# Kernel tuning notes

Hardware: AMD Instinct MI355X
Metric: run time of the kernel (lower is better)

Reference implementation:

```python
"""One inference step of a hybrid streaming encoder trunk (DEPTH layers), run for two request groups that share the same weights.

Layer: x += W_o( g_A * P_A(HGRN2(h)) + g_B * P_B(FoX(h)) ), h = RMSNorm(x); then x += W2 relu(W1 RMSNorm(x))^2.
All token-mixer inputs and both branch gates come from ONE combined input projection of h.
Both mixers are per-frame causal, which is stricter than the chunk-causal requirement.
The HGRN2 recurrence runs in blocks of CHUNK frames, and each frame still reads only state from frames at or before itself.
Forgetting attention is swept in 128-query blocks over the prompt.

Inputs:
  x_prompt        (BATCH, SEQ, D_MODEL)       first SEQ frames of BATCH new streams (positions 0..SEQ-1)
  x_sample        (DEC_BATCH, DEC_SEQ, D_MODEL) next frames of DEC_BATCH running streams (positions PAST_LEN..)
  cache_fox_k     (DEPTH, DEC_BATCH, PAST_LEN, H_B, DH_B)  cached FoX keys
  cache_fox_v     (DEPTH, DEC_BATCH, PAST_LEN, H_B, DH_B)  cached FoX values
  cache_fox_logf  (DEPTH, DEC_BATCH, PAST_LEN, H_B)        cached per-row, per-head log forget values
  state_hgrn      (DEPTH, DEC_BATCH, H_A, DK_A, DV_A)      HGRN2 recurrent state
  weights (see setup_inputs)

Returns the tuple
  (y_prompt   (BATCH, SEQ, D_MODEL),
   y_sample   (DEC_BATCH, DEC_SEQ, D_MODEL),
   new_k_p    (DEPTH, BATCH, SEQ, H_B, DH_B),
   new_v_p    (DEPTH, BATCH, SEQ, H_B, DH_B),
   new_lf_p   (DEPTH, BATCH, SEQ, H_B),
   new_S_p    (DEPTH, BATCH, H_A, DK_A, DV_A),
   new_k_s    (DEPTH, DEC_BATCH, DEC_SEQ, H_B, DH_B),
   new_v_s    (DEPTH, DEC_BATCH, DEC_SEQ, H_B, DH_B),
   new_lf_s   (DEPTH, DEC_BATCH, DEC_SEQ, H_B),
   new_S_s    (DEPTH, DEC_BATCH, H_A, DK_A, DV_A))
"""
import jax, jax.numpy as jnp
from jax import lax
import numpy as np

D_MODEL = 2048
BATCH = 2
SEQ = 4096
DEPTH = 1
DEC_BATCH = 32
DEC_SEQ = 32
PAST_LEN = 4096

CHUNK = 64
Q_BLOCK = 128
H_A = 8
DK_A = 128
DV_A = 128
W_A = H_A * DK_A
WV_A = H_A * DV_A
H_B = 8
DH_B = 128
W_B = H_B * DH_B
D_FF = 4 * D_MODEL
N_BRANCH = 2
EPS = 1e-6
FOX_FORGET_BIAS = 2.0
IN_SIZES = (W_A, W_A, WV_A, WV_A, W_B, W_B, W_B, H_B, N_BRANCH * D_MODEL)
N_IN = W_A * 2 + WV_A * 2 + W_B * 3 + H_B + N_BRANCH * D_MODEL


def _in_splits():
    return [int(v) for v in np.cumsum(IN_SIZES)[:-1]]


def rmsnorm(x, g):
    xf = x.astype(jnp.float32)
    y = xf * lax.rsqrt(jnp.mean(xf * xf, axis=-1, keepdims=True) + EPS)
    return (y * g.astype(jnp.float32)).astype(x.dtype)


def _gla_block(S, blk):
    q, k, v, lf = blk
    C = q.shape[1]
    b = jnp.cumsum(lf, axis=1)
    causal = jnp.tril(jnp.ones((C, C), dtype=bool))
    diff = b[:, :, None] - b[:, None, :]
    decay = jnp.exp(jnp.where(causal[None, :, :, None, None], diff, -jnp.inf))
    attn = jnp.einsum('bthd,bshd,btshd->bths', q, k, decay)
    o = (jnp.einsum('bthd,bhde->bthe', q * jnp.exp(b), S)
         + jnp.einsum('bths,bshe->bthe', attn, v))
    b_end = b[:, -1]
    S_new = (jnp.exp(b_end)[..., None] * S
             + jnp.einsum('bshd,bshe->bhde', k * jnp.exp(b_end[:, None] - b), v))
    return S_new, o


def hgrn2_mix(S0, q, k, v, lf):
    B, L = q.shape[0], q.shape[1]
    if L <= CHUNK:
        return _gla_block(S0, (q, k, v, lf))
    n = L // CHUNK
    def blocks(a):
        return jnp.moveaxis(a.reshape((B, n, CHUNK) + a.shape[2:]), 1, 0)
    S_new, o = lax.scan(_gla_block, S0, (blocks(q), blocks(k), blocks(v), blocks(lf)))
    o = jnp.moveaxis(o, 0, 1).reshape((B, L) + o.shape[3:])
    return S_new, o


def fox_attend(q, cq, qpos, k, v, ck, kpos):
    s = jnp.einsum('bthd,bshd->bhts', q, k).astype(jnp.float32) * (DH_B ** -0.5)
    s = s + jnp.moveaxis(cq, 2, 1)[..., None] - jnp.moveaxis(ck, 2, 1)[:, :, None, :]
    mask = kpos[None, :] <= qpos[:, None]
    p = jax.nn.softmax(jnp.where(mask[None, None], s, -jnp.inf), axis=-1)
    return jnp.einsum('bhts,bshd->bthd', p.astype(v.dtype), v)


def fox_prompt(q, k, v, lf):
    B, L = q.shape[0], q.shape[1]
    c = jnp.cumsum(lf, axis=1)
    pos = jnp.arange(L)
    nb = L // Q_BLOCK
    qb = jnp.moveaxis(q.reshape(B, nb, Q_BLOCK, H_B, DH_B), 1, 0)
    cb = jnp.moveaxis(c.reshape(B, nb, Q_BLOCK, H_B), 1, 0)
    pb = pos.reshape(nb, Q_BLOCK)
    o = lax.map(lambda a: fox_attend(a[0], a[1], a[2], k, v, c, pos), (qb, cb, pb))
    return jnp.moveaxis(o, 0, 1).reshape(B, L, H_B, DH_B)


def fox_sample(q, k, v, lf, ck, cv, clf):
    P = ck.shape[1]
    T = q.shape[1]
    k_all = jnp.concatenate([ck, k], axis=1)
    v_all = jnp.concatenate([cv, v], axis=1)
    c_all = jnp.cumsum(jnp.concatenate([clf.astype(jnp.float32), lf], axis=1), axis=1)
    kpos = jnp.arange(P + T)
    return fox_attend(q, c_all[:, P:], P + jnp.arange(T), k_all, v_all, c_all, kpos)


def _layer(x, S0, past, norm1, w_in, b_fox_f, lb, gnorm_a, w_pa, w_pb, w_o, norm2, w1, w2):
    B, L, _ = x.shape
    h = rmsnorm(x, norm1)
    proj = h @ w_in
    a_q, a_f, a_i, a_g, b_q, b_k, b_v, b_fl, gate = jnp.split(proj, _in_splits(), axis=-1)
    fa = lb + (1.0 - lb) * jax.nn.sigmoid(a_f.astype(jnp.float32))
    lf_a = jnp.log(fa).reshape(B, L, H_A, DK_A)
    qa = jax.nn.silu(a_q).reshape(B, L, H_A, DK_A)
    ka = (1.0 - fa).reshape(B, L, H_A, DK_A)
    va = a_i.reshape(B, L, H_A, DV_A)
    S_new, oa = hgrn2_mix(S0, qa, ka, va, lf_a)
    oa = rmsnorm(oa, gnorm_a) * jax.nn.silu(a_g.astype(jnp.float32)).reshape(B, L, H_A, DV_A)
    oa = oa.reshape(B, L, WV_A).astype(x.dtype)
    qb = b_q.reshape(B, L, H_B, DH_B)
    kb = b_k.reshape(B, L, H_B, DH_B)
    vb = b_v.reshape(B, L, H_B, DH_B)
    lf_b = jax.nn.log_sigmoid(b_fl.astype(jnp.float32) + b_fox_f.astype(jnp.float32))
    if past is None:
        ob = fox_prompt(qb, kb, vb, lf_b)
    else:
        ob = fox_sample(qb, kb, vb, lf_b, past[0], past[1], past[2])
    ob = ob.reshape(B, L, W_B).astype(x.dtype)
    g = jax.nn.sigmoid(gate.astype(jnp.float32)).astype(x.dtype)
    g_a, g_b = jnp.split(g, 2, axis=-1)
    merged = g_a * (oa @ w_pa) + g_b * (ob @ w_pb)
    x = x + merged @ w_o
    u = jnp.square(jax.nn.relu(rmsnorm(x, norm2) @ w1))
    x = x + u @ w2
    return x, S_new, kb, vb, lf_b


def setup_inputs(seed: int = 0) -> dict:
    key = jax.random.key(seed)
    ks = jax.random.split(key, 20)
    f32 = jnp.float32
    def nrm(k, shape, scale):
        return jax.random.normal(k, shape, f32) * scale
    return {
        'x_prompt': nrm(ks[0], (BATCH, SEQ, D_MODEL), 1.0),
        'x_sample': nrm(ks[1], (DEC_BATCH, DEC_SEQ, D_MODEL), 1.0),
        'cache_fox_k': nrm(ks[2], (DEPTH, DEC_BATCH, PAST_LEN, H_B, DH_B), 1.0),
        'cache_fox_v': nrm(ks[3], (DEPTH, DEC_BATCH, PAST_LEN, H_B, DH_B), 1.0),
        'cache_fox_logf': jax.nn.log_sigmoid(nrm(ks[4], (DEPTH, DEC_BATCH, PAST_LEN, H_B), 1.0) + FOX_FORGET_BIAS),
        'state_hgrn': nrm(ks[5], (DEPTH, DEC_BATCH, H_A, DK_A, DV_A), 0.5),
        'norm1': 1.0 + nrm(ks[6], (DEPTH, D_MODEL), 0.01),
        'w_in': nrm(ks[7], (DEPTH, D_MODEL, N_IN), D_MODEL ** -0.5),
        'b_fox_f': FOX_FORGET_BIAS + nrm(ks[8], (DEPTH, H_B), 0.1),
        'lb_logits': nrm(ks[9], (DEPTH + 1, W_A), 0.1),
        'gnorm_a': 1.0 + nrm(ks[10], (DEPTH, DV_A), 0.01),
        'w_pa': nrm(ks[11], (DEPTH, WV_A, D_MODEL), WV_A ** -0.5),
        'w_pb': nrm(ks[12], (DEPTH, W_B, D_MODEL), W_B ** -0.5),
        'w_o': nrm(ks[13], (DEPTH, D_MODEL, D_MODEL), D_MODEL ** -0.5),
        'norm2': 1.0 + nrm(ks[14], (DEPTH, D_MODEL), 0.01),
        'w1': nrm(ks[15], (DEPTH, D_MODEL, D_FF), D_MODEL ** -0.5),
        'w2': nrm(ks[16], (DEPTH, D_FF, D_MODEL), D_FF ** -0.5),
        'norm_f': 1.0 + nrm(ks[17], (D_MODEL,), 0.01),
    }


def reference(x_prompt, x_sample, cache_fox_k, cache_fox_v, cache_fox_logf, state_hgrn,
              norm1, w_in, b_fox_f, lb_logits, gnorm_a, w_pa, w_pb, w_o, norm2, w1, w2, norm_f):
    lower = jnp.cumsum(jax.nn.softmax(lb_logits.astype(jnp.float32), axis=0), axis=0)
    xp, xs = x_prompt, x_sample
    kp_l, vp_l, lfp_l, Sp_l, ks_l, vs_l, lfs_l, Ss_l = [], [], [], [], [], [], [], []
    for l in range(DEPTH):
        wts = (norm1[l], w_in[l], b_fox_f[l], lower[l], gnorm_a[l], w_pa[l], w_pb[l],
               w_o[l], norm2[l], w1[l], w2[l])
        S0 = jnp.zeros((xp.shape[0], H_A, DK_A, DV_A), jnp.float32)
        xp, Sp, kp, vp, lfp = _layer(xp, S0, None, *wts)
        xs, Ss, ks, vs, lfs = _layer(xs, state_hgrn[l],
                                     (cache_fox_k[l], cache_fox_v[l], cache_fox_logf[l]), *wts)
        kp_l.append(kp); vp_l.append(vp); lfp_l.append(lfp); Sp_l.append(Sp)
        ks_l.append(ks); vs_l.append(vs); lfs_l.append(lfs); Ss_l.append(Ss)
    y_prompt = rmsnorm(xp, norm_f)
    y_sample = rmsnorm(xs, norm_f)
    return (y_prompt, y_sample,
            jnp.stack(kp_l), jnp.stack(vp_l), jnp.stack(lfp_l), jnp.stack(Sp_l),
            jnp.stack(ks_l), jnp.stack(vs_l), jnp.stack(lfs_l), jnp.stack(Ss_l))
```

## Files before the change

kernel.hip:

```cpp
#include <hip/hip_runtime.h>
#include <cstdio>
#include <cstdint>

constexpr int D_MODEL = 2048, SEQ = 4096, NB_P = 2, NB_S = 32, T_S = 32, PAST = 4096;
constexpr int MP = NB_P * SEQ;
constexpr int MS = NB_S * T_S;
constexpr int MROWS = MP + MS;
constexpr int NH = 8, DH = 128, W1K = 1024;
constexpr int D_FF = 8192;
constexpr int N_IN = 11272;
constexpr int N_INP = 11264;
constexpr int COL_FL = 7168;
constexpr int CHK = 32;
constexpr int NCH = SEQ / CHK;
constexpr int NU_P = NB_P * NH * NCH;
constexpr int NU_S = NB_S * NH;
constexpr int NU = NU_P + NU_S;
constexpr int SKV_S = PAST + T_S;
constexpr float EPS = 1e-6f;
constexpr float LOG2E = 1.4426950408889634f;
constexpr float QSCALE = 0.08838834764831845f * LOG2E;

#define GAS __attribute__((address_space(1)))
#define LAS __attribute__((address_space(3)))
// ... 52 lines not shown
constexpr size_t WS_CTL = 0, CTL_ZERO_BYTES = 1 * MiB;
constexpr size_t WS_WIN = 2 * MiB;
constexpr size_t WS_WP = 46 * MiB;
constexpr size_t WS_WO = 54 * MiB;
constexpr size_t WS_W1 = 62 * MiB;
constexpr size_t WS_W2 = 94 * MiB;
constexpr size_t WS_H = 126 * MiB;
constexpr size_t WS_QA = 162 * MiB, WS_VA = 180 * MiB, WS_GA = 198 * MiB, WS_QB = 216 * MiB, WS_KB = 234 * MiB, WS_VB = 252 * MiB;
constexpr size_t WS_LFA = 270 * MiB;
constexpr size_t WS_G = 306 * MiB;
constexpr size_t WS_LFB = 378 * MiB;
constexpr size_t WS_LB = 379 * MiB;
constexpr size_t WS_C2P = 380 * MiB;
constexpr size_t WS_C2S = 381 * MiB;
constexpr size_t WS_QN = 379 * MiB + 65536;
constexpr size_t WS_DEC = 386 * MiB;
constexpr size_t WS_DS = 388 * MiB;
constexpr size_t WS_SP = 532 * MiB;
constexpr size_t WS_OAB = 596 * MiB;
constexpr size_t WS_T1 = 632 * MiB;
constexpr size_t WS_MG = 704 * MiB;
constexpr size_t WS_X1 = 740 * MiB;
constexpr size_t WS_U = 812 * MiB;
constexpr size_t WS_END = 956 * MiB;
constexpr int CW_BAR = 4096;
constexpr int CW_KMAX = 16384;
constexpr size_t OUT_Y = 0, OUT_KP = (size_t)MROWS * 2048, OUT_VP = OUT_KP + (size_t)MP * 1024, OUT_LFP = OUT_VP + (size_t)MP * 1024, OUT_SP = OUT_LFP + (size_t)MP * 8,
                 OUT_KS = OUT_SP + (size_t)NB_P * NH * 128 * 128, OUT_VS = OUT_KS + (size_t)MS * 1024, OUT_LFS = OUT_VS + (size_t)MS * 1024, OUT_SS = OUT_LFS + (size_t)MS * 8,
                 OUT_END = OUT_SS + (size_t)NB_S * NH * 128 * 128;
constexpr int NWAVES = 8;
constexpr int RING_OFF = 0, RING_BYTES = 131072;
constexpr int LDSCTL_OFF = RING_BYTES, MISC_OFF = LDSCTL_OFF + 320;
constexpr int SCR_OFF = RING_BYTES + 1024;
constexpr int QIMG_OFF = SCR_OFF + 8192;
constexpr int LDS_BYTES = 163840;

#define RLX_AGENT __ATOMIC_RELAXED, __HIP_MEMORY_SCOPE_AGENT
namespace pg8 {
#define PG8_LAS __attribute__((address_space(3)))
typedef unsigned short bf16_t;
// ... 244 lines not shown
                    const int c = col0 + bj * HALF;
                    float v[8];
#pragma unroll
                    for (int e = 0; e < 4; ++e) { v[e] = acc[ai][bj][m][0][e]; v[4 + e] = acc[ai][bj][m][1][e]; }
                    if (MODE == 0) {
                        float g[8]; unpack8(*(const u32x4*)(G + (size_t)r * 4096 + c), g);
                        float* t = T1 + (size_t)r * 2048 + c;
                        *(f32x4*)t = (f32x4){v[0] * g[0], v[1] * g[1], v[2] * g[2], v[3] * g[3]}; *(f32x4*)(t + 4) = (f32x4){v[4] * g[4], v[5] * g[5], v[6] * g[6], v[7] * g[7]};
                    } else if (MODE == 1) {
                        float g[8]; unpack8(*(const u32x4*)(G + (size_t)r * 4096 + 2048 + c), g);
                        const float* t = T1 + (size_t)r * 2048 + c; const f32x4 t0 = *(const f32x4*)t, t1 = *(const f32x4*)(t + 4);
                        u32x4 w; w[0] = pk2(t0[0] + v[0] * g[0], t0[1] + v[1] * g[1]); w[1] = pk2(t0[2] + v[2] * g[2], t0[3] + v[3] * g[3]);
                        w[2] = pk2(t1[0] + v[4] * g[4], t1[1] + v[5] * g[5]); w[3] = pk2(t1[2] + v[6] * g[6], t1[3] + v[7] * g[7]);
                        *(u32x4*)(O + (size_t)r * 2048 + c) = w;
                    } else {
#pragma unroll
                        for (int e = 0; e < 8; ++e) { const float t = fmaxf(v[e], 0.f); v[e] = t * t; }
                        u32x4 w; w[0] = pk2(v[0], v[1]); w[1] = pk2(v[2], v[3]); w[2] = pk2(v[4], v[5]); w[3] = pk2(v[6], v[7]);
                        *(u32x4*)(O + (size_t)r * ld + c) = w;
                    }
                }
            }
    }
};

struct EpiMerge {
    static constexpr bool PERM = true, AFTER_DRAIN = false, MID = true;
    const bf16* G; bf16* MG; float* slab;
    DI int tmid(const Unit& u) const { return (u.ks < 0) ? (W1K / BK) : -1; }
    DI void mid(f32x4 (&acc)[2][2][4][2], const Unit& u0, int wr, int wc, int fr, int fq) const {
        Unit u = u0; asm volatile("" : "+s"(u.pm), "+s"(u.pn));
        { int ln; asm volatile("v_mbcnt_lo_u32_b32 %0, -1, 0\n\tv_mbcnt_hi_u32_b32 %0, -1, %0" : "=v"(ln)); fr = ln & 15; fq = ln >> 4; }
// ... 32 lines not shown
struct SplitOrder {
    StaticOrder full; int nN, KT, KS;
    __device__ __forceinline__ void init(int N, int K, int G, int c, int KS_) { full.init(MP, N, G, c); nN = N / BM; KT = K / BK; KS = KS_; }
    __device__ __forceinline__ bool next(int i, Unit& u) const {
        const int L = i * full.G + full.c, nsp = (MS / BM) * nN * KS;
        if (L >= full.nwg + nsp) return false;
        const bool isfull = L < full.nwg;
        int pmf, pnf; full.map(isfull ? L : 0, pmf, pnf);
        const int s = isfull ? 0 : L - full.nwg, ks = s % KS, tile = s / KS, ntk = KT / KS;
        u = Unit{isfull ? pmf : MP / BM + tile / nN, isfull ? pnf : tile % nN, isfull ? 0 : ks * ntk, isfull ? 0 : ntk, isfull ? -1 : ks};
        return true;
    }
    __device__ __forceinline__ void a_ready(const Unit&) const {}
    __device__ __forceinline__ void done(const Unit&) const {}
};
struct EpiResid {
    static constexpr bool PERM = false, AFTER_DRAIN = false, MID = false;
    const float* base; float* out; float* slab;
    DI void operator()(const f32x4 (&acc)[2][2][4][2], const Unit& u, int wr, int wc, int fr, int fq) const {
        const int row0 = u.pm * BM + wr * 64 + fr, col0 = u.pn * BM + wc * 32 + 4 * fq;
        if (u.ks < 0) {
#pragma unroll
            for (int ai = 0; ai < 2; ++ai)
#pragma unroll
                for (int m = 0; m < 4; ++m) { const size_t off = (size_t)(row0 + ai * HALF + m * 16) * 2048 + col0;
#pragma unroll
                    for (int bj = 0; bj < 2; ++bj)
#pragma unroll
                        for (int n = 0; n < 2; ++n) { const f32x4 b = *(const f32x4*)(base + off + bj * HALF + n * 16); *(f32x4*)(out + off + bj * HALF + n * 16) = b + acc[ai][bj][m][n]; } }
        } else {
            float* sl = slab + (size_t)u.ks * ((size_t)MS * 2048) - (size_t)MP * 2048;
#pragma unroll
            for (int ai = 0; ai < 2; ++ai)
#pragma unroll
                for (int m = 0; m < 4; ++m) { const size_t off = (size_t)(row0 + ai * HALF + m * 16) * 2048 + col0;
#pragma unroll
                    for (int bj = 0; bj < 2; ++bj)
#pragma unroll
                        for (int n = 0; n < 2; ++n) *(f32x4*)(sl + off + bj * HALF + n * 16) = acc[ai][bj][m][n]; }
        }
    }
};
}
#define XB_TMO      128
// ... 62 lines not shown
        }
    }
    __syncthreads();
}


struct Frame {
    LAS uchar* lds;
    int tid, lane, wave, G, bid;
    const float *x_p, *x_s, *ck, *cv, *clf, *st0, *norm1, *w_in, *b_fox, *lb_logits, *gnorm, *w_pa, *w_pb, *w_o, *norm2, *w1, *w2, *norm_f;
    float* out; uchar* ws;
};
template <class T> DI T* wsp(const Frame& F, size_t off) { return (T*)(F.ws + off); }
DI const float* xrow(const Frame& F, int row) { return row < MP ? F.x_p + (size_t)row * D_MODEL : F.x_s + (size_t)(row - MP) * D_MODEL; }

DI void p0_transpose_item(const float* W, int ldw, int ldt, bf16* WT, int nblk, int shift_from, int shift, LAS uchar* img, const FragAddr& fa, int item, int lane) {
    const int kb = item / nblk, nb = item % nblk, k0 = 64 * kb, n0 = 64 * nb, n0s = n0 + (n0 >= shift_from ? shift : 0);
    const float* src = W + (size_t)(k0 + (lane >> 4)) * ldw + n0s + 4 * (lane & 15);
    f32x4 r[16];
#pragma unroll
    for (int i = 0; i < 16; ++i) r[i] = *(const f32x4*)(src + (size_t)(4 * i) * ldw);
#pragma unroll
    for (int i = 0; i < 16; ++i) *(LAS u32x2*)(img + off_a((unsigned)(4 * i + (lane >> 4)), (unsigned)((lane & 15) >> 1)) + 8 * (lane & 1)) = (u32x2){pk2(r[i][0], r[i][1]), pk2(r[i][2], r[i][3])};
    bf16* dst = WT + (size_t)(n0 + (lane & 31)) * ldt + k0 + 8 * (lane >> 5);
#pragma unroll
    for (int c = 0; c < 2; ++c)
#pragma unroll
        for (int ks = 0; ks < 4; ++ks) { const bf16x8 v = frag_tr<false>(img, fa, 0, c, ks); *(bf16x8*)(dst + (size_t)(32 * c) * ldt + 16 * ks) = v; }
}
template <bool WITH_FL> DI void rms_row_bf16(const Frame& F, const float* xr, const float* g, bf16* orow, int row) {
    const f32x4* xv = (const f32x4*)xr + F.lane; const f32x4* gv = (const f32x4*)g + F.lane;
    f32x4 v[8]; float s = 0.f;
#pragma unroll
    for (int j = 0; j < 8; ++j) { v[j] = xv[64 * j]; s += (v[j][0] * v[j][0] + v[j][1] * v[j][1]) + (v[j][2] * v[j][2] + v[j][3] * v[j][3]); }
    const float rstd = 1.0f / sqrtf(wave_sum(s) * (1.0f / D_MODEL) + EPS);
    u32x2* o8 = (u32x2*)orow + F.lane;
// ... 23 lines not shown
    const int gw = F.bid * NWAVES + F.wave, NGW = F.G * NWAVES;
    { const int gid = F.bid * 512 + F.tid; if (gid < W1K) { const float a = F.lb_logits[gid], b = F.lb_logits[W1K + gid]; wsp<float>(F, WS_LB)[gid] = 1.0f / (1.0f + expf(b - a)); } }
    for (int idx = F.tid; idx < D_MODEL * 2; idx += NWAVES * 64) { const int k = idx >> 1, hf = idx & 1; const f32x4 w = *(const f32x4*)(F.w_in + (size_t)k * N_IN + COL_FL + 4 * hf);
        LAS float* t = (LAS float*)(F.lds + RING_OFF) + (4 * hf) * D_MODEL + k; t[0] = w[0]; t[D_MODEL] = w[1]; t[2 * D_MODEL] = w[2]; t[3 * D_MODEL] = w[3]; }
    __syncthreads();
    for (int m = gw; m < MROWS; m += NGW) rms_row_bf16<true>(F, xrow(F, m), F.norm1, wsp<bf16>(F, WS_H) + (size_t)m * D_MODEL, m);
    __syncthreads();
    constexpr int I_IN = (D_MODEL / 64) * (N_INP / 64), I_PA = (W1K / 64) * (D_MODEL / 64), I_O = (D_MODEL / 64) * (D_MODEL / 64), I_1 = (D_MODEL / 64) * (D_FF / 64), I_2 = (D_FF / 64) * (D_MODEL / 64);
    constexpr int NITEMS = I_IN + 2 * I_PA + I_O + I_1 + I_2;
    for (int it = gw; it < NITEMS; it += NGW) {
        int r = it;
        if (r < I_IN) { p0_transpose_item(F.w_in, N_IN, D_MODEL, wsp<bf16>(F, WS_WIN), N_INP / 64, COL_FL, 8, img, fa, r, F.lane); continue; } r -= I_IN;
        if (r < I_PA) { p0_transpose_item(F.w_pa, D_MODEL, D_MODEL, wsp<bf16>(F, WS_WP), D_MODEL / 64, 1 << 30, 0, img, fa, r, F.lane); continue; } r -= I_PA;
        if (r < I_PA) { p0_transpose_item(F.w_pb, D_MODEL, D_MODEL, wsp<bf16>(F, WS_WP) + W1K, D_MODEL / 64, 1 << 30, 0, img, fa, r, F.lane); continue; } r -= I_PA;
        if (r < I_O) { p0_transpose_item(F.w_o, D_MODEL, D_MODEL, wsp<bf16>(F, WS_WO), D_MODEL / 64, 1 << 30, 0, img, fa, r, F.lane); continue; } r -= I_O;
        if (r < I_1) { p0_transpose_item(F.w1, D_FF, D_MODEL, wsp<bf16>(F, WS_W1), D_FF / 64, 1 << 30, 0, img, fa, r, F.lane); continue; } r -= I_1;
        p0_transpose_item(F.w2, D_MODEL, D_FF, wsp<bf16>(F, WS_W2), D_MODEL / 64, 1 << 30, 0, img, fa, r, F.lane);
    }
}

DI void scan_rows(const float* src, int n, float (&carry)[8], float* dst, size_t dstride, int j0, int lane) {
    for (int i0 = 0; i0 < n; i0 += 64) {
        const int j = i0 + lane; const bool ok = j < n;
        float v[8];
        { f32x4 a = {0.f, 0.f, 0.f, 0.f}, b = {0.f, 0.f, 0.f, 0.f}; if (ok) { a = *(const f32x4*)(src + (size_t)j * 8); b = *(const f32x4*)(src + (size_t)j * 8 + 4); }
          v[0] = a[0]; v[1] = a[1]; v[2] = a[2]; v[3] = a[3]; v[4] = b[0]; v[5] = b[1]; v[6] = b[2]; v[7] = b[3]; }
#pragma unroll
        for (int h = 0; h < 8; ++h) {
#pragma unroll
            for (int o = 1; o < 64; o <<= 1) { const float t = __shfl_up(v[h], o); if (lane >= o) v[h] += t; }
            v[h] += carry[h];
// ... 259 lines not shown
        __syncthreads();
        const float totss = (red[t] + red[32 + t]) + (red[64 + t] + red[96 + t]);
        const float rstd = 1.0f / sqrtf(totss * (1.0f / DH) + EPS);
#pragma unroll
        for (int g = 0; g < 4; ++g) {
            const int e0 = 32 * et + 8 * g + 4 * h;
            const f32x4 gn = *(const f32x4*)(F.gnorm + e0);
            const float v0 = o[4 * g + 0] * rstd * gn[0] * bf_lo(gw2[g][0]), v1 = o[4 * g + 1] * rstd * gn[1] * bf_hi(gw2[g][0]), v2 = o[4 * g + 2] * rstd * gn[2] * bf_lo(gw2[g][1]), v3 = o[4 * g + 3] * rstd * gn[3] * bf_hi(gw2[g][1]);
            *(u32x2*)(oa + e0) = (u32x2){pk2(v0, v1), pk2(v2, v3)};
        }
        __syncthreads();
    }
#undef HG_LOAD_SP
}

template <bool QLDS> DI bool flash_qk(const bool MASK, const bf16x8 (&qf)[8], LAS uchar* qimg, LAS uchar* kimg, int R0, const f32x4 (&ckv)[4], float cq2, int kabs0, int qabs, float& m, float& l, f32x16 (&o)[4], bf16x8& pf0, bf16x8& pf1, int lane, const FragAddr& fa) {
    const int h = lane >> 5;
    f32x16 s;
#pragma unroll
    for (int i = 0; i < 16; ++i) s[i] = 0.f;
#pragma unroll
    for (int ks = 0; ks < 8; ++ks) s = MFMA32(frag_row(kimg, fa, R0, ks), QLDS ? frag_row(qimg, fa, 0, ks) : qf[ks], s);
    float mx = -INFINITY;
#pragma unroll
    for (int g = 0; g < 4; ++g) {
        const f32x4 ck = ckv[g];
#pragma unroll
        for (int e = 0; e < 4; ++e) {
            float v = s[4 * g + e] + (cq2 - ck[e]);
            if (MASK) { const int key = kabs0 + 8 * g + 4 * h + e; v = (key <= qabs) ? v : -INFINITY; }
            s[4 * g + e] = v; mx = fmaxf(mx, v);
        }
    }
    mx = fmaxf(mx, __shfl_xor(mx, 32));
    if (__all(mx < m - 150.f)) return false;
    if (__any(mx > m)) {
        const float mn = fmaxf(m, mx), alpha = fexp2(m - mn);
        m = mn; l *= alpha;
#pragma unroll
        for (int dt = 0; dt < 4; ++dt) o[dt] = o[dt] * alpha;
    }
    float ps = 0.f;
#pragma unroll
    for (int i = 0; i < 16; ++i) { const float p = fexp2(s[i] - m); s[i] = p; ps += p; }
    l += ps;
    pf0 = pack_acc(s, 0); pf1 = pack_acc(s, 1);
    return true;
}
DI void flash_pv(LAS uchar* vimg, int R0, const bf16x8& pf0, const bf16x8& pf1, f32x16 (&o)[4], const FragAddr& fa) {
#pragma unroll
    for (int dt = 0; dt < 4; ++dt) o[dt] = MFMA32(frag_tr<true>(vimg, fa, R0, dt, 0), pf0, o[dt]);
#pragma unroll
    for (int dt = 0; dt < 4; ++dt) o[dt] = MFMA32(frag_tr<true>(vimg, fa, R0, dt, 1), pf1, o[dt]);
}

DI void attn_prompt_unit(const Frame& F, int bh, int qb) {
    const int lane = F.lane, w = F.wave, wq = w & 3, wk = w >> 2, h = lane >> 5, c = lane & 31, tid = F.tid;
    const int b = bh >> 3, head = bh & 7;
    const FragAddr fa = make_frag_addr(lane);
    const bf16* Qg = wsp<bf16>(F, WS_QB) + (size_t)b * SEQ * W1K + head * DH;
    const bf16* Kg = wsp<bf16>(F, WS_KB) + (size_t)b * SEQ * W1K + head * DH;
    const bf16* Vg = wsp<bf16>(F, WS_VB) + (size_t)b * SEQ * W1K + head * DH;
// ... 71 lines not shown
                const f32x4 p = xb[(dt * 4 + g) * 64 + lane];
                const float v0 = (o[dt][4 * g] * a0 + p[0] * a1) * inv, v1 = (o[dt][4 * g + 1] * a0 + p[1] * a1) * inv, v2 = (o[dt][4 * g + 2] * a0 + p[2] * a1) * inv, v3 = (o[dt][4 * g + 3] * a0 + p[3] * a1) * inv;
                *(u32x2*)(og + 32 * dt + 8 * g + 4 * h) = (u32x2){pk2(v0, v1), pk2(v2, v3)};
            }
    }
    __syncthreads();
}
DI void p6_attn_prompt(const Frame& F) {
#pragma unroll 1
    for (int j = 2 * F.bid; j < 2 * NB_P * NH * 16; j += ((j & 1) ? 2 * F.G - 1 : 1)) {
        const int item = j >> 1, bh = item >> 4, p = item & 15;
        attn_prompt_unit(F, bh, (j & 1) ? p : 31 - p);
    }
}

DI void cache_tile_to_image(const float* src, LAS uchar* img, int lrow, int lch) {
    const float* p = src + (size_t)lrow * (NH * DH) + lch * 4;
#pragma unroll
    for (int hf = 0; hf < 2; ++hf) {
        f32x4 r[8];
#pragma unroll
        for (int i = 0; i < 8; ++i) r[i] = __builtin_nontemporal_load((const f32x4*)(p + (size_t)(2 * (8 * hf + i)) * (NH * DH)));
#pragma unroll
        for (int i = 0; i < 8; ++i) { const int row = 2 * (8 * hf + i) + lrow;
            *(LAS u32x2*)(img + off_a((unsigned)row, (unsigned)(lch >> 1)) + 8 * (lch & 1)) = (u32x2){pk2(r[i][0], r[i][1]), pk2(r[i][2], r[i][3])}; }
    }
}
DI void attn_sample_unit(const Frame& F, int su) {
    const int lane = F.lane, w = F.wave, h = lane >> 5, c = lane & 31;
    const int b = su >> 3, head = su & 7;
    const FragAddr fa = make_frag_addr(lane);
    LAS uchar* kimg = F.lds + RING_OFF + w * 16384; LAS uchar* vimg = kimg + 8192;
    const float* c2 = wsp<float>(F, WS_C2S) + (size_t)su * SKV_S;
    const int rowq = MP + b * T_S + c;
    bf16x8 qf[8];
#pragma unroll
    for (int ks = 0; ks < 8; ++ks) qf[ks] = (bf16x8){0, 0, 0, 0, 0, 0, 0, 0};
    LAS uchar* qimg = F.lds + QIMG_OFF;
    { const int row = F.tid >> 4, ch = F.tid & 15;
      *(LAS u32x4*)(qimg + off_a((unsigned)row, (unsigned)ch)) = *(const u32x4*)(wsp<bf16>(F, WS_QB) + (size_t)(MP + b * T_S + row) * W1K + head * DH + ch * 8); }
    __syncthreads();
    const float cq2 = c2[PAST + c];
    float m = -1e30f, l = 0.f; f32x16 o[4];
#pragma unroll
    for (int dt = 0; dt < 4; ++dt)
#pragma unroll
        for (int i = 0; i < 16; ++i) o[dt][i] = 0.f;
    bf16x8 pf0, pf1;
    if (w == 0) {
        const bf16* kg = wsp<bf16>(F, WS_KB) + (size_t)(MP + b * T_S) * W1K + head * DH; const bf16* vg = wsp<bf16>(F, WS_VB) + (size_t)(MP + b * T_S) * W1K + head * DH;
#pragma unroll
        for (int i = 0; i < 8; ++i) { const int idx = lane + 64 * i, row = idx >> 4, ch = idx & 15;
            *(LAS u32x4*)(kimg + off_a((unsigned)row, (unsigned)ch)) = *(const u32x4*)(kg + (size_t)row * W1K + ch * 8);
            *(LAS u32x4*)(vimg + off_a((unsigned)row, (unsigned)ch)) = *(const u32x4*)(vg + (size_t)row * W1K + ch * 8); }
        f32x4 ckv[4];
#pragma unroll
        for (int g = 0; g < 4; ++g) ckv[g] = *(const f32x4*)(c2 + PAST + 8 * g + 4 * h);
        if (flash_qk<true>(true, qf, qimg, kimg, 0, ckv, cq2, 0, c, m, l, o, pf0, pf1, lane, fa)) flash_pv(vimg, 0, pf0, pf1, o, fa);
    }
    const float* kb = F.ck + ((size_t)b * PAST * NH + head) * DH; const float* vb = F.cv + ((size_t)b * PAST * NH + head) * DH;
    const int lrow = lane >> 5, lch = lane & 31;
    for (int jt = PAST / 32 - 1 - w; jt >= 0; jt -= NWAVES) {
        f32x4 ckv[4];
#pragma unroll
        for (int g = 0; g < 4; ++g) ckv[g] = *(const f32x4*)(c2 + 32 * jt + 8 * g + 4 * h);
        cache_tile_to_image(kb + (size_t)(32 * jt) * (NH * DH), kimg, lrow, lch);
        if (flash_qk<true>(false, qf, qimg, kimg, 0, ckv, cq2, 0, 0, m, l, o, pf0, pf1, lane, fa)) {
            cache_tile_to_image(vb + (size_t)(32 * jt) * (NH * DH), vimg, lrow, lch);
            flash_pv(vimg, 0, pf0, pf1, o, fa);
        }
    }
    LAS float* ms = (LAS float*)(F.lds + SCR_OFF);
    l += __shfl_xor(l, 32);
    if (h == 0) ms[w * 32 + c] = m;
    __syncthreads();
    float mg = ms[c];
#pragma unroll
    for (int j = 1; j < 8; ++j) mg = fmaxf(mg, ms[j * 32 + c]);
    const float a = fexp2(m - mg);
    if (h == 0) ms[256 + w * 32 + c] = l * a;
    LAS uchar* po = F.lds + RING_OFF + w * 16384;
#pragma unroll
    for (int dt = 0; dt < 4; ++dt)
#pragma unroll
        for (int g = 0; g < 4; ++g) { const unsigned chk = (unsigned)(8 * dt + 2 * g + h) ^ (unsigned)c;
            *(LAS f32x4*)(po + c * 512 + chk * 16) = (f32x4){o[dt][4 * g] * a, o[dt][4 * g + 1] * a, o[dt][4 * g + 2] * a, o[dt][4 * g + 3] * a}; }
    __syncthreads();
// ... 26 lines not shown
    for (int m = gw; m < MS; m += NGW) {
        f32x4 v[8];
#pragma unroll
        for (int j = 0; j < 8; ++j) v[j] = (f32x4){0.f, 0.f, 0.f, 0.f};
#pragma unroll 2
        for (int ks = 0; ks < 8; ++ks) { const f32x4* sv = (const f32x4*)(wsp<float>(F, WS_T1) + ((size_t)ks * MS + m) * D_MODEL) + F.lane;
#pragma unroll
            for (int j = 0; j < 8; ++j) v[j] += sv[64 * j]; }
        u32x2* o8 = (u32x2*)(wsp<bf16>(F, WS_MG) + (size_t)(MP + m) * D_MODEL) + F.lane;
#pragma unroll
        for (int j = 0; j < 8; ++j) o8[64 * j] = (u32x2){pk2(v[j][0], v[j][1]), pk2(v[j][2], v[j][3])};
    }
}
DI void p_norm2(const Frame& F) {
    const int gw = F.bid * NWAVES + F.wave, NGW = F.G * NWAVES;
    for (int m = gw; m < MROWS; m += NGW) {
        float* x1r = wsp<float>(F, WS_X1) + (size_t)m * D_MODEL;
        f32x4 v[8];
        if (m < MP) { const f32x4* xv = (const f32x4*)x1r + F.lane;
#pragma unroll
            for (int j = 0; j < 8; ++j) v[j] = xv[64 * j]; }
        else { slab_row_sum(F, F.x_s + (size_t)(m - MP) * D_MODEL, m - MP, v);
#pragma unroll
            for (int j = 0; j < 8; ++j) ((f32x4*)x1r + F.lane)[64 * j] = v[j]; }
        float s = 0.f;
#pragma unroll
        for (int j = 0; j < 8; ++j) s += (v[j][0] * v[j][0] + v[j][1] * v[j][1]) + (v[j][2] * v[j][2] + v[j][3] * v[j][3]);
        const float rstd = 1.0f / sqrtf(wave_sum(s) * (1.0f / D_MODEL) + EPS);
        u32x2* o8 = (u32x2*)(wsp<bf16>(F, WS_H) + (size_t)m * D_MODEL) + F.lane; const f32x4* gv = (const f32x4*)F.norm2 + F.lane;
#pragma unroll
        for (int j = 0; j < 8; ++j) { const f32x4 hh = v[j] * rstd * gv[64 * j]; o8[64 * j] = (u32x2){pk2(hh[0], hh[1]), pk2(hh[2], hh[3])}; }
    }
}
DI void p_norm_final(const Frame& F) {
    const int gw = F.bid * NWAVES + F.wave, NGW = F.G * NWAVES;
    for (int m = gw; m < MROWS; m += NGW) {
        f32x4* xv = (f32x4*)(F.out + OUT_Y + (size_t)m * D_MODEL) + F.lane; const f32x4* gv = (const f32x4*)F.norm_f + F.lane;
        f32x4 v[8]; float s = 0.f;
        if (m < MP) {
#pragma unroll
            for (int j = 0; j < 8; ++j) v[j] = xv[64 * j]; }
        else slab_row_sum(F, wsp<float>(F, WS_X1) + (size_t)m * D_MODEL, m - MP, v);
#pragma unroll
        for (int j = 0; j < 8; ++j) s += (v[j][0] * v[j][0] + v[j][1] * v[j][1]) + (v[j][2] * v[j][2] + v[j][3] * v[j][3]);
        const float rstd = 1.0f / sqrtf(wave_sum(s) * (1.0f / D_MODEL) + EPS);
#pragma unroll
// ... 26 lines not shown
#ifndef DUP_MASK
#define DUP_MASK 0u
#endif
#define RUNPH(k, ...) if (IN(k)) { __VA_ARGS__ if ((DUP_MASK >> (k)) & 1u) { xcd_barrier(bar); __VA_ARGS__ } }
    LAS uchar* ring = F.lds + RING_OFF;

    RUNPH(0, { p0_prologue(F); }) SEAM(0);
    RUNPH(1, {
        pg8::Gemm g{wsp<bf16>(F, WS_H), wsp<bf16>(F, WS_WIN), MROWS, N_INP, D_MODEL}; pg8::InProjOrder S; S.init(F.G, F.bid);
        pg8::EpiInProj E{F.ws, F.out};
        pg8::gemm_phase<pg8::EpiInProj, pg8::InProjOrder, true, true>(ring, g, S, E);
        if (F.bid >= 192) { const int task = (F.bid - 192) * NWAVES + F.wave; if (task < N_SCAN_TASKS) scan_task(F, task); }
    }) SEAM(1);
    RUNPH(2, { p_combine_gate(F); p_attn_stats(F); p3_hgrn_local(F); }) SEAM(2);
    RUNPH(3, { p4_hgrn_scan(F); }) SEAM(3);
    RUNPH(4, { p5_hgrn_out(F); }) SEAM(4);
    RUNPH(5, { p6_attn_prompt(F); }) SEAM(5);
    RUNPH(6, { p6_attn_sample(F); }) SEAM(6);
    RUNPH(7, {
        pg8::Gemm g{wsp<bf16>(F, WS_OAB), wsp<bf16>(F, WS_WP), MROWS, D_MODEL, D_MODEL}; pg8::SplitOrder S; S.init(D_MODEL, D_MODEL, F.G, F.bid, 8);
        pg8::EpiMerge E{wsp<bf16>(F, WS_G), wsp<bf16>(F, WS_MG), wsp<float>(F, WS_T1)};
        pg8::gemm_phase<pg8::EpiMerge, pg8::SplitOrder, true, true>(ring, g, S, E);
    }) SEAM(7);
    RUNPH(8, { p_combine_mg(F); }) SEAM(8);
    RUNPH(9, {
        pg8::Gemm g{wsp<bf16>(F, WS_MG), wsp<bf16>(F, WS_WO), MROWS, D_MODEL, D_MODEL}; pg8::SplitOrder S; S.init(D_MODEL, D_MODEL, F.G, F.bid, 8);
        pg8::EpiResid E{F.x_p, wsp<float>(F, WS_X1), wsp<float>(F, WS_T1)};
        pg8::gemm_phase<pg8::EpiResid, pg8::SplitOrder, true, true>(ring, g, S, E);
    }) SEAM(9);
    RUNPH(10, { p_norm2(F); }) SEAM(10);
    RUNPH(11, {
        pg8::Gemm g{wsp<bf16>(F, WS_H), wsp<bf16>(F, WS_W1), MROWS, D_FF, D_MODEL}; pg8::StaticOrder S; S.init(MROWS, D_FF, F.G, F.bid);
        pg8::EpiMix<2> E{nullptr, nullptr, wsp<bf16>(F, WS_U), D_FF};
        pg8::gemm_phase<pg8::EpiMix<2>, pg8::StaticOrder, true, true>(ring, g, S, E);
    }) SEAM(11);
    RUNPH(12, {
        pg8::Gemm g{wsp<bf16>(F, WS_U), wsp<bf16>(F, WS_W2), MROWS, D_MODEL, D_FF}; pg8::SplitOrder S; S.init(D_MODEL, D_FF, F.G, F.bid, 8);
        pg8::EpiResid E{wsp<float>(F, WS_X1), F.out + OUT_Y, wsp<float>(F, WS_T1)};
        pg8::gemm_phase<pg8::EpiResid, pg8::SplitOrder, true, true>(ring, g, S, E);
    }) SEAM(12);
    RUNPH(13, { p_norm_final(F); })
#undef IN
#undef SEAM
}

#ifndef MK_ONE_LAUNCH
#define MK_ONE_LAUNCH 1
#endif
extern "C" void kernel_launch(void* const* d_in, const int* in_sizes, int n_in, void* d_out, int out_size, void* d_ws, size_t ws_size, hipStream_t stream) {
    static int grid = 0;
    if (grid == 0) {
        if (n_in != 18 || (size_t)out_size != OUT_END || ws_size < WS_END) { fprintf(stderr, "kernel_launch: unexpected sizes: n_in %d out %d ws %zu (need out %zu ws %zu)\n", n_in, out_size, ws_size, (size_t)OUT_END, (size_t)WS_END); grid = -1; return; }
        int dev = 0, cus = 0, per_cu = 0;
        if (hipGetDevice(&dev) != hipSuccess || hipDeviceGetAttribute(&cus, hipDeviceAttributeMultiprocessorCount, dev) != hipSuccess) { grid = -1; return; }
// ... 21 lines not shown
```

Measured before the change: 1.662 ms.

## Fold RMSNorm2 into W1 and epilogues, merge attention phases, prefetch cache tiles

The norm2 gain is folded into the transposed W1 weights. The residual GEMM epilogue writes unnormalized bf16 rows and per-tile sums of squares, and the per-row rstd is applied after relu-squared in the W1 epilogue, which removes most of the separate norm2 pass over the prompt rows. The hgrn-out, prompt-attention and sample-attention phases are merged into one phase with per-block ordering, which removes two grid barriers. The sample-attention loop double-buffers K cache tiles in registers and uses precomputed LDS write offsets. Risks include more register pressure and bf16 rounding of the unnormalized activations.

```diff
diff --git a/kernel.hip b/kernel.hip
--- a/kernel.hip
+++ b/kernel.hip
@@ -90,6 +90,7 @@
 constexpr size_t WS_C2P = 380 * MiB;
 constexpr size_t WS_C2S = 381 * MiB;
 constexpr size_t WS_QN = 379 * MiB + 65536;
+constexpr size_t WS_SSP = 956 * MiB;
 constexpr size_t WS_DEC = 386 * MiB;
 constexpr size_t WS_DS = 388 * MiB;
 constexpr size_t WS_SP = 532 * MiB;
@@ -98,8 +99,9 @@
 constexpr size_t WS_MG = 704 * MiB;
 constexpr size_t WS_X1 = 740 * MiB;
 constexpr size_t WS_U = 812 * MiB;
-constexpr size_t WS_END = 956 * MiB;
+constexpr size_t WS_END = 958 * MiB;
 constexpr int CW_BAR = 4096;
+constexpr int CW_SUMSQ = 32768;
 constexpr int CW_KMAX = 16384;
 constexpr size_t OUT_Y = 0, OUT_KP = (size_t)MROWS * 2048, OUT_VP = OUT_KP + (size_t)MP * 1024, OUT_LFP = OUT_VP + (size_t)MP * 1024, OUT_SP = OUT_LFP + (size_t)MP * 8,
                  OUT_KS = OUT_SP + (size_t)NB_P * NH * 128 * 128, OUT_VS = OUT_KS + (size_t)MS * 1024, OUT_LFS = OUT_VS + (size_t)MS * 1024, OUT_SS = OUT_LFS + (size_t)MS * 8,
@@ -374,8 +376,9 @@
                         w[2] = pk2(t1[0] + v[4] * g[4], t1[1] + v[5] * g[5]); w[3] = pk2(t1[2] + v[6] * g[6], t1[3] + v[7] * g[7]);
                         *(u32x4*)(O + (size_t)r * 2048 + c) = w;
                     } else {
-#pragma unroll
-                        for (int e = 0; e < 8; ++e) { const float t = fmaxf(v[e], 0.f); v[e] = t * t; }
+                        const float rs2 = 1.0f / (T1[r] * (1.0f / D_MODEL) + EPS);
+#pragma unroll
+                        for (int e = 0; e < 8; ++e) { const float t = fmaxf(v[e], 0.f); v[e] = t * t * rs2; }
                         u32x4 w; w[0] = pk2(v[0], v[1]); w[1] = pk2(v[2], v[3]); w[2] = pk2(v[4], v[5]); w[3] = pk2(v[6], v[7]);
                         *(u32x4*)(O + (size_t)r * ld + c) = w;
                     }
@@ -438,20 +441,22 @@
     __device__ __forceinline__ void a_ready(const Unit&) const {}
     __device__ __forceinline__ void done(const Unit&) const {}
 };
-struct EpiResid {
+template <bool XB> struct EpiResid {
     static constexpr bool PERM = false, AFTER_DRAIN = false, MID = false;
-    const float* base; float* out; float* slab;
+    const float* base; float* out; float* slab; bf16* xb; float* sumsq;
     DI void operator()(const f32x4 (&acc)[2][2][4][2], const Unit& u, int wr, int wc, int fr, int fq) const {
         const int row0 = u.pm * BM + wr * 64 + fr, col0 = u.pn * BM + wc * 32 + 4 * fq;
         if (u.ks < 0) {
 #pragma unroll
             for (int ai = 0; ai < 2; ++ai)
 #pragma unroll
-                for (int m = 0; m < 4; ++m) { const size_t off = (size_t)(row0 + ai * HALF + m * 16) * 2048 + col0;
+                for (int m = 0; m < 4; ++m) { const int r = row0 + ai * HALF + m * 16; const size_t off = (size_t)r * 2048 + col0; float ss = 0.f;
 #pragma unroll
                     for (int bj = 0; bj < 2; ++bj)
 #pragma unroll
-                        for (int n = 0; n < 2; ++n) { const f32x4 b = *(const f32x4*)(base + off + bj * HALF + n * 16); *(f32x4*)(out + off + bj * HALF + n * 16) = b + acc[ai][bj][m][n]; } }
+                        for (int n = 0; n < 2; ++n) { const f32x4 b = *(const f32x4*)(base + off + bj * HALF + n * 16); const f32x4 v = b + acc[ai][bj][m][n]; *(f32x4*)(out + off + bj * HALF + n * 16) = v;
+                            if (XB) { *(u32x2*)(xb + off + bj * HALF + n * 16) = (u32x2){pk2(v[0], v[1]), pk2(v[2], v[3])}; ss += (v[0] * v[0] + v[1] * v[1]) + (v[2] * v[2] + v[3] * v[3]); } }
+                    if (XB) { ss += __shfl_xor(ss, 16); ss += __shfl_xor(ss, 32); if (fq == 0) sumsq[(size_t)r * 32 + u.pn * 4 + wc] = ss; } }
         } else {
             float* sl = slab + (size_t)u.ks * ((size_t)MS * 2048) - (size_t)MP * 2048;
 #pragma unroll
@@ -544,12 +549,15 @@
 template <class T> DI T* wsp(const Frame& F, size_t off) { return (T*)(F.ws + off); }
 DI const float* xrow(const Frame& F, int row) { return row < MP ? F.x_p + (size_t)row * D_MODEL : F.x_s + (size_t)(row - MP) * D_MODEL; }
 
-DI void p0_transpose_item(const float* W, int ldw, int ldt, bf16* WT, int nblk, int shift_from, int shift, LAS uchar* img, const FragAddr& fa, int item, int lane) {
+DI void p0_transpose_item(const float* W, int ldw, int ldt, bf16* WT, int nblk, int shift_from, int shift, LAS uchar* img, const FragAddr& fa, int item, int lane, const float* kscale = nullptr) {
     const int kb = item / nblk, nb = item % nblk, k0 = 64 * kb, n0 = 64 * nb, n0s = n0 + (n0 >= shift_from ? shift : 0);
     const float* src = W + (size_t)(k0 + (lane >> 4)) * ldw + n0s + 4 * (lane & 15);
     f32x4 r[16];
 #pragma unroll
     for (int i = 0; i < 16; ++i) r[i] = *(const f32x4*)(src + (size_t)(4 * i) * ldw);
+    if (kscale) {
+#pragma unroll
+        for (int i = 0; i < 16; ++i) r[i] = r[i] * kscale[k0 + 4 * i + (lane >> 4)]; }
 #pragma unroll
     for (int i = 0; i < 16; ++i) *(LAS u32x2*)(img + off_a((unsigned)(4 * i + (lane >> 4)), (unsigned)((lane & 15) >> 1)) + 8 * (lane & 1)) = (u32x2){pk2(r[i][0], r[i][1]), pk2(r[i][2], r[i][3])};
     bf16* dst = WT + (size_t)(n0 + (lane & 31)) * ldt + k0 + 8 * (lane >> 5);
@@ -603,7 +611,7 @@
         if (r < I_PA) { p0_transpose_item(F.w_pa, D_MODEL, D_MODEL, wsp<bf16>(F, WS_WP), D_MODEL / 64, 1 << 30, 0, img, fa, r, F.lane); continue; } r -= I_PA;
         if (r < I_PA) { p0_transpose_item(F.w_pb, D_MODEL, D_MODEL, wsp<bf16>(F, WS_WP) + W1K, D_MODEL / 64, 1 << 30, 0, img, fa, r, F.lane); continue; } r -= I_PA;
         if (r < I_O) { p0_transpose_item(F.w_o, D_MODEL, D_MODEL, wsp<bf16>(F, WS_WO), D_MODEL / 64, 1 << 30, 0, img, fa, r, F.lane); continue; } r -= I_O;
-        if (r < I_1) { p0_transpose_item(F.w1, D_FF, D_MODEL, wsp<bf16>(F, WS_W1), D_FF / 64, 1 << 30, 0, img, fa, r, F.lane); continue; } r -= I_1;
+        if (r < I_1) { p0_transpose_item(F.w1, D_FF, D_MODEL, wsp<bf16>(F, WS_W1), D_FF / 64, 1 << 30, 0, img, fa, r, F.lane, F.norm2); continue; } r -= I_1;
         p0_transpose_item(F.w2, D_MODEL, D_FF, wsp<bf16>(F, WS_W2), D_MODEL / 64, 1 << 30, 0, img, fa, r, F.lane);
     }
 }
@@ -893,14 +901,13 @@
 #undef HG_LOAD_SP
 }
 
-template <bool QLDS> DI bool flash_qk(const bool MASK, const bf16x8 (&qf)[8], LAS uchar* qimg, LAS uchar* kimg, int R0, const f32x4 (&ckv)[4], float cq2, int kabs0, int qabs, float& m, float& l, f32x16 (&o)[4], bf16x8& pf0, bf16x8& pf1, int lane, const FragAddr& fa) {
+template <bool QLDS> DI void flash_scores(const bool MASK, const bf16x8 (&qf)[8], LAS uchar* qimg, LAS uchar* kimg, int R0, const f32x4 (&ckv)[4], float cq2, int kabs0, int qabs, f32x16& s, float& mx, int lane, const FragAddr& fa) {
     const int h = lane >> 5;
-    f32x16 s;
 #pragma unroll
     for (int i = 0; i < 16; ++i) s[i] = 0.f;
 #pragma unroll
-    for (int ks = 0; ks < 8; ++ks) s = MFMA32(frag_row(kimg, fa, R0, ks), QLDS ? frag_row(qimg, fa, 0, ks) : qf[ks], s);
-    float mx = -INFINITY;
+    for (int ks = 0; ks < 8; ++ks) { s = MFMA32(frag_row(kimg, fa, R0, ks), QLDS ? frag_row(qimg, fa, 0, ks) : qf[ks], s); if (QLDS && (ks & 1)) asm volatile("" ::: "memory"); }
+    mx = -INFINITY;
 #pragma unroll
     for (int g = 0; g < 4; ++g) {
         const f32x4 ck = ckv[g];
@@ -912,6 +919,8 @@
         }
     }
     mx = fmaxf(mx, __shfl_xor(mx, 32));
+}
+DI bool flash_softmax(f32x16& s, float mx, float& m, float& l, f32x16 (&o)[4], bf16x8& pf0, bf16x8& pf1) {
     if (__all(mx < m - 150.f)) return false;
     if (__any(mx > m)) {
         const float mn = fmaxf(m, mx), alpha = fexp2(m - mn);
@@ -925,6 +934,11 @@
     l += ps;
     pf0 = pack_acc(s, 0); pf1 = pack_acc(s, 1);
     return true;
+}
+template <bool QLDS> DI bool flash_qk(const bool MASK, const bf16x8 (&qf)[8], LAS uchar* qimg, LAS uchar* kimg, int R0, const f32x4 (&ckv)[4], float cq2, int kabs0, int qabs, float& m, float& l, f32x16 (&o)[4], bf16x8& pf0, bf16x8& pf1, int lane, const FragAddr& fa) {
+    f32x16 s; float mx;
+    flash_scores<QLDS>(MASK, qf, qimg, kimg, R0, ckv, cq2, kabs0, qabs, s, mx, lane, fa);
+    return flash_softmax(s, mx, m, l, o, pf0, pf1);
 }
 DI void flash_pv(LAS uchar* vimg, int R0, const bf16x8& pf0, const bf16x8& pf1, f32x16 (&o)[4], const FragAddr& fa) {
 #pragma unroll
@@ -1026,25 +1040,30 @@
     }
 }
 
-DI void cache_tile_to_image(const float* src, LAS uchar* img, int lrow, int lch) {
+struct TileWr { unsigned tb[4]; };
+DI TileWr make_tile_wr(int lane) { TileWr t; const unsigned lrow = lane >> 5, lch = lane & 31, ch = lch >> 1;
+#pragma unroll
+    for (unsigned k = 0; k < 4; ++k) t.tb[k] = 512u * (ch >> 2) + 64u * lrow + 16u * ((ch & 3u) ^ k) + 8u * (lch & 1u);
+    return t; }
+DI unsigned tile_wr_off(const TileWr& t, int i) { return t.tb[(i >> 1) & 3] + 2048u * (unsigned)(i >> 2) + 128u * (unsigned)(i & 3); }
+DI void cache_tile_to_image(const float* src, LAS uchar* img, int lrow, int lch, const TileWr& tw) {
     const float* p = src + (size_t)lrow * (NH * DH) + lch * 4;
 #pragma unroll
-    for (int hf = 0; hf < 2; ++hf) {
-        f32x4 r[8];
-#pragma unroll
-        for (int i = 0; i < 8; ++i) r[i] = __builtin_nontemporal_load((const f32x4*)(p + (size_t)(2 * (8 * hf + i)) * (NH * DH)));
-#pragma unroll
-        for (int i = 0; i < 8; ++i) { const int row = 2 * (8 * hf + i) + lrow;
-            *(LAS u32x2*)(img + off_a((unsigned)row, (unsigned)(lch >> 1)) + 8 * (lch & 1)) = (u32x2){pk2(r[i][0], r[i][1]), pk2(r[i][2], r[i][3])}; }
+    for (int qt = 0; qt < 4; ++qt) {
+        f32x4 r[4];
+#pragma unroll
+        for (int i = 0; i < 4; ++i) r[i] = __builtin_nontemporal_load((const f32x4*)(p + (size_t)(2 * (4 * qt + i)) * (NH * DH)));
+#pragma unroll
+        for (int i = 0; i < 4; ++i) *(LAS u32x2*)(img + tile_wr_off(tw, 4 * qt + i)) = (u32x2){pk2(r[i][0], r[i][1]), pk2(r[i][2], r[i][3])};
+        asm volatile("" ::: "memory");
     }
 }
 DI void attn_sample_unit(const Frame& F, int su) {
-    const int lane = F.lane, w = F.wave, h = lane >> 5, c = lane & 31;
+    const int lane = F.lane, w = F.wave;
     const int b = su >> 3, head = su & 7;
     const FragAddr fa = make_frag_addr(lane);
     LAS uchar* kimg = F.lds + RING_OFF + w * 16384; LAS uchar* vimg = kimg + 8192;
     const float* c2 = wsp<float>(F, WS_C2S) + (size_t)su * SKV_S;
-    const int rowq = MP + b * T_S + c;
     bf16x8 qf[8];
 #pragma unroll
     for (int ks = 0; ks < 8; ++ks) qf[ks] = (bf16x8){0, 0, 0, 0, 0, 0, 0, 0};
@@ -1052,7 +1071,7 @@
     { const int row = F.tid >> 4, ch = F.tid & 15;
       *(LAS u32x4*)(qimg + off_a((unsigned)row, (unsigned)ch)) = *(const u32x4*)(wsp<bf16>(F, WS_QB) + (size_t)(MP + b * T_S + row) * W1K + head * DH + ch * 8); }
     __syncthreads();
-    const float cq2 = c2[PAST + c];
+    const float cq2 = c2[PAST + (lane & 31)];
     float m = -1e30f, l = 0.f; f32x16 o[4];
 #pragma unroll
     for (int dt = 0; dt < 4; ++dt)
@@ -1067,22 +1086,35 @@
             *(LAS u32x4*)(vimg + off_a((unsigned)row, (unsigned)ch)) = *(const u32x4*)(vg + (size_t)row * W1K + ch * 8); }
         f32x4 ckv[4];
 #pragma unroll
-        for (int g = 0; g < 4; ++g) ckv[g] = *(const f32x4*)(c2 + PAST + 8 * g + 4 * h);
-        if (flash_qk<true>(true, qf, qimg, kimg, 0, ckv, cq2, 0, c, m, l, o, pf0, pf1, lane, fa)) flash_pv(vimg, 0, pf0, pf1, o, fa);
+        for (int g = 0; g < 4; ++g) ckv[g] = *(const f32x4*)(c2 + PAST + 8 * g + 4 * (lane >> 5));
+        if (flash_qk<true>(true, qf, qimg, kimg, 0, ckv, cq2, 0, lane & 31, m, l, o, pf0, pf1, lane, fa)) flash_pv(vimg, 0, pf0, pf1, o, fa);
     }
     const float* kb = F.ck + ((size_t)b * PAST * NH + head) * DH; const float* vb = F.cv + ((size_t)b * PAST * NH + head) * DH;
     const int lrow = lane >> 5, lch = lane & 31;
-    for (int jt = PAST / 32 - 1 - w; jt >= 0; jt -= NWAVES) {
-        f32x4 ckv[4];
-#pragma unroll
-        for (int g = 0; g < 4; ++g) ckv[g] = *(const f32x4*)(c2 + 32 * jt + 8 * g + 4 * h);
-        cache_tile_to_image(kb + (size_t)(32 * jt) * (NH * DH), kimg, lrow, lch);
-        if (flash_qk<true>(false, qf, qimg, kimg, 0, ckv, cq2, 0, 0, m, l, o, pf0, pf1, lane, fa)) {
-            cache_tile_to_image(vb + (size_t)(32 * jt) * (NH * DH), vimg, lrow, lch);
+    f32x4 kp[16], ckv[4];
+    const TileWr tw = make_tile_wr(lane);
+#define SA_LOADK(jx) do { _Pragma("unroll") for (int g = 0; g < 4; ++g) ckv[g] = *(const f32x4*)(c2 + 32 * (jx) + 8 * g + 4 * (lane >> 5)); \
+        const float* p_ = kb + (size_t)(32 * (jx) + lrow) * (NH * DH) + lch * 4; _Pragma("unroll") for (int i = 0; i < 16; ++i) kp[i] = __builtin_nontemporal_load((const f32x4*)(p_ + (size_t)(2 * i) * (NH * DH))); } while (0)
+#define SA_WRITEK() do { _Pragma("unroll") for (int i = 0; i < 16; ++i) *(LAS u32x2*)(kimg + tile_wr_off(tw, i)) = (u32x2){pk2(kp[i][0], kp[i][1]), pk2(kp[i][2], kp[i][3])}; } while (0)
+    int jt = PAST / 32 - 1 - w;
+    SA_LOADK(jt);
+    for (; jt >= 0; jt -= NWAVES) {
+        SA_WRITEK();
+        f32x16 s; float mx;
+        flash_scores<true>(false, qf, qimg, kimg, 0, ckv, cq2, 0, 0, s, mx, lane, fa);
+        const int jn = jt - NWAVES;
+        if (jn >= 0) SA_LOADK(jn);
+        if (flash_softmax(s, mx, m, l, o, pf0, pf1)) {
+            cache_tile_to_image(vb + (size_t)(32 * jt) * (NH * DH), vimg, lrow, lch, tw);
             flash_pv(vimg, 0, pf0, pf1, o, fa);
         }
     }
+#undef SA_LOADK
+#undef SA_WRITEK
     LAS float* ms = (LAS float*)(F.lds + SCR_OFF);
+    int c, h;
+    { int ln; asm volatile("v_mbcnt_lo_u32_b32 %0, -1, 0\n\tv_mbcnt_hi_u32_b32 %0, -1, %0" : "=v"(ln)); c = ln & 31; h = ln >> 5; }
+    const int rowq = MP + b * T_S + c;
     l += __shfl_xor(l, 32);
     if (h == 0) ms[w * 32 + c] = m;
     __syncthreads();
@@ -1139,22 +1171,24 @@
 }
 DI void p_norm2(const Frame& F) {
     const int gw = F.bid * NWAVES + F.wave, NGW = F.G * NWAVES;
-    for (int m = gw; m < MROWS; m += NGW) {
+    for (int m = MP + gw; m < MROWS; m += NGW) {
         float* x1r = wsp<float>(F, WS_X1) + (size_t)m * D_MODEL;
         f32x4 v[8];
-        if (m < MP) { const f32x4* xv = (const f32x4*)x1r + F.lane;
-#pragma unroll
-            for (int j = 0; j < 8; ++j) v[j] = xv[64 * j]; }
-        else { slab_row_sum(F, F.x_s + (size_t)(m - MP) * D_MODEL, m - MP, v);
-#pragma unroll
-            for (int j = 0; j < 8; ++j) ((f32x4*)x1r + F.lane)[64 * j] = v[j]; }
+        slab_row_sum(F, F.x_s + (size_t)(m - MP) * D_MODEL, m - MP, v);
         float s = 0.f;
-#pragma unroll
-        for (int j = 0; j < 8; ++j) s += (v[j][0] * v[j][0] + v[j][1] * v[j][1]) + (v[j][2] * v[j][2] + v[j][3] * v[j][3]);
-        const float rstd = 1.0f / sqrtf(wave_sum(s) * (1.0f / D_MODEL) + EPS);
-        u32x2* o8 = (u32x2*)(wsp<bf16>(F, WS_H) + (size_t)m * D_MODEL) + F.lane; const f32x4* gv = (const f32x4*)F.norm2 + F.lane;
-#pragma unroll
-        for (int j = 0; j < 8; ++j) { const f32x4 hh = v[j] * rstd * gv[64 * j]; o8[64 * j] = (u32x2){pk2(hh[0], hh[1]), pk2(hh[2], hh[3])}; }
+        u32x2* o8 = (u32x2*)(wsp<bf16>(F, WS_H) + (size_t)m * D_MODEL) + F.lane;
+#pragma unroll
+        for (int j = 0; j < 8; ++j) { ((f32x4*)x1r + F.lane)[64 * j] = v[j]; o8[64 * j] = (u32x2){pk2(v[j][0], v[j][1]), pk2(v[j][2], v[j][3])};
+            s += (v[j][0] * v[j][0] + v[j][1] * v[j][1]) + (v[j][2] * v[j][2] + v[j][3] * v[j][3]); }
+        s = wave_sum(s);
+        if (F.lane == 0) ((float*)(F.ws + WS_CTL) + CW_SUMSQ)[m] = s;
+    }
+    for (int r = F.bid * 512 + F.tid; r < MP; r += F.G * 512) {
+        const f32x4* p = (const f32x4*)(wsp<float>(F, WS_SSP) + (size_t)r * 32);
+        f32x4 a = p[0];
+#pragma unroll
+        for (int i = 1; i < 8; ++i) a += p[i];
+        ((float*)(F.ws + WS_CTL) + CW_SUMSQ)[r] = (a[0] + a[1]) + (a[2] + a[3]);
     }
 }
 DI void p_norm_final(const Frame& F) {
@@ -1211,9 +1245,7 @@
     }) SEAM(1);
     RUNPH(2, { p_combine_gate(F); p_attn_stats(F); p3_hgrn_local(F); }) SEAM(2);
     RUNPH(3, { p4_hgrn_scan(F); }) SEAM(3);
-    RUNPH(4, { p5_hgrn_out(F); }) SEAM(4);
-    RUNPH(5, { p6_attn_prompt(F); }) SEAM(5);
-    RUNPH(6, { p6_attn_sample(F); }) SEAM(6);
+    RUNPH(4, { if ((F.bid >> 3) & 1) { p6_attn_prompt(F); p6_attn_sample(F); p5_hgrn_out(F); } else { p6_attn_sample(F); p5_hgrn_out(F); p6_attn_prompt(F); } }) SEAM(4);
     RUNPH(7, {
         pg8::Gemm g{wsp<bf16>(F, WS_OAB), wsp<bf16>(F, WS_WP), MROWS, D_MODEL, D_MODEL}; pg8::SplitOrder S; S.init(D_MODEL, D_MODEL, F.G, F.bid, 8);
         pg8::EpiMerge E{wsp<bf16>(F, WS_G), wsp<bf16>(F, WS_MG), wsp<float>(F, WS_T1)};
@@ -1222,19 +1254,19 @@
     RUNPH(8, { p_combine_mg(F); }) SEAM(8);
     RUNPH(9, {
         pg8::Gemm g{wsp<bf16>(F, WS_MG), wsp<bf16>(F, WS_WO), MROWS, D_MODEL, D_MODEL}; pg8::SplitOrder S; S.init(D_MODEL, D_MODEL, F.G, F.bid, 8);
-        pg8::EpiResid E{F.x_p, wsp<float>(F, WS_X1), wsp<float>(F, WS_T1)};
-        pg8::gemm_phase<pg8::EpiResid, pg8::SplitOrder, true, true>(ring, g, S, E);
+        pg8::EpiResid<true> E{F.x_p, wsp<float>(F, WS_X1), wsp<float>(F, WS_T1), wsp<bf16>(F, WS_H), wsp<float>(F, WS_SSP)};
+        pg8::gemm_phase<pg8::EpiResid<true>, pg8::SplitOrder, true, true>(ring, g, S, E);
     }) SEAM(9);
     RUNPH(10, { p_norm2(F); }) SEAM(10);
     RUNPH(11, {
         pg8::Gemm g{wsp<bf16>(F, WS_H), wsp<bf16>(F, WS_W1), MROWS, D_FF, D_MODEL}; pg8::StaticOrder S; S.init(MROWS, D_FF, F.G, F.bid);
-        pg8::EpiMix<2> E{nullptr, nullptr, wsp<bf16>(F, WS_U), D_FF};
+        pg8::EpiMix<2> E{nullptr, (float*)(F.ws + WS_CTL) + CW_SUMSQ, wsp<bf16>(F, WS_U), D_FF};
         pg8::gemm_phase<pg8::EpiMix<2>, pg8::StaticOrder, true, true>(ring, g, S, E);
     }) SEAM(11);
     RUNPH(12, {
         pg8::Gemm g{wsp<bf16>(F, WS_U), wsp<bf16>(F, WS_W2), MROWS, D_MODEL, D_FF}; pg8::SplitOrder S; S.init(D_MODEL, D_FF, F.G, F.bid, 8);
-        pg8::EpiResid E{wsp<float>(F, WS_X1), F.out + OUT_Y, wsp<float>(F, WS_T1)};
-        pg8::gemm_phase<pg8::EpiResid, pg8::SplitOrder, true, true>(ring, g, S, E);
+        pg8::EpiResid<false> E{wsp<float>(F, WS_X1), F.out + OUT_Y, wsp<float>(F, WS_T1), nullptr, nullptr};
+        pg8::gemm_phase<pg8::EpiResid<false>, pg8::SplitOrder, true, true>(ring, g, S, E);
     }) SEAM(12);
     RUNPH(13, { p_norm_final(F); })
 #undef IN
```

Measured after the change: 1.650 ms. No clear change (-0.7%).
